# Optimization experiments

Measured on AMD Instinct MI355X. Metric: run time of the kernel, lower is better.

The kernel has to match this reference:

```python
import math
import jax
import jax.numpy as jnp
from jax import lax
import numpy as np

D_MODEL = 1024
BATCH = 32
SEQ = 256
DEPTH = 4
DEC_BATCH = 8
DEC_SEQ = 2048
PAST_LEN = 512

GRID_W = 64
N_MIXERS = 3
LAYER_KIND = tuple(l % N_MIXERS for l in range(DEPTH))
LAYER_SLOT = tuple(LAYER_KIND[:l].count(LAYER_KIND[l]) for l in range(DEPTH))
N_DIFF = LAYER_KIND.count(0)
N_RET = LAYER_KIND.count(1)
N_HGRN = LAYER_KIND.count(2)

DA_HEADS = 8
DA_HEAD_DIM = 64
DA_V_DIM = 2 * DA_HEAD_DIM
DA_WIDTH = DA_HEADS * DA_V_DIM
DA_QK = 2 * DA_HEADS * DA_HEAD_DIM
DA_IN = 2 * DA_QK + 2 * DA_WIDTH
ROPE_BASE = 10000.0
Q_BLOCK = 128

RET_HEADS = 8
RET_DK = 128
RET_DV = 256
RET_WIDTH = RET_HEADS * RET_DV
RET_QK = RET_HEADS * RET_DK
RET_IN = 2 * RET_QK + 2 * RET_WIDTH

HG_HEADS = 8
HG_DK = 128
HG_DV = D_MODEL // HG_HEADS
HG_F = HG_HEADS * HG_DK
HG_WIDTH = HG_HEADS * HG_DV
HG_IN = 3 * HG_F + 2 * HG_WIDTH

CHUNK = 64
EPS = 1e-6


def rms_norm(x, gain=None):
    xf = x.astype(jnp.float32)
    y = xf * lax.rsqrt(jnp.mean(xf * xf, axis=-1, keepdims=True) + EPS)
    if gain is not None:
        y = y * gain.astype(jnp.float32)
    return y.astype(x.dtype)


def modulation(cvec, w, b):
    m = jax.nn.silu(cvec) @ w + b
    shift, scale, gate = jnp.split(m, 3, axis=-1)
    return shift[:, None, :], scale[:, None, :], gate[:, None, :]


def axial_rope(x):
    B, T, S, hd = x.shape
    rows = T // GRID_W
    row = jnp.repeat(jnp.arange(rows), GRID_W)
    col = jnp.broadcast_to(jnp.arange(GRID_W), (rows, GRID_W)).reshape(-1)
    n_pair = hd // 4
    inv = ROPE_BASE ** (-jnp.arange(n_pair, dtype=jnp.float32) / n_pair)
    ang = jnp.concatenate([row[:, None] * inv, col[:, None] * inv], axis=-1)
    cos = jnp.cos(ang)[None, :, None, :]
    sin = jnp.sin(ang)[None, :, None, :]
    xf = x.astype(jnp.float32).reshape(B, T, S, hd // 2, 2)
    x1, x2 = xf[..., 0], xf[..., 1]
    out = jnp.stack([x1 * cos - x2 * sin, x1 * sin + x2 * cos], axis=-1)
    return out.reshape(B, T, S, hd).astype(x.dtype)


def to_chunks(x):
    B, T = x.shape[:2]
    return jnp.moveaxis(x.reshape(B, T // CHUNK, CHUNK, *x.shape[2:]), 1, 0)


def from_chunks(x):
    n, B, C = x.shape[:3]
    return jnp.moveaxis(x, 0, 1).reshape(B, n * C, *x.shape[3:])


def diff_softmax_attend(q, k, v, lam):
    B, Tq, S, dh = q.shape
    H = S // 2
    nb = Tq // Q_BLOCK
    qb = jnp.moveaxis(q.reshape(B, nb, Q_BLOCK, S, dh), 1, 0)

    def block(qblk):
        s = jnp.einsum('bqsd,bksd->bsqk', qblk, k).astype(jnp.float32)
        p = jax.nn.softmax(s, axis=-1).reshape(B, H, 2, Q_BLOCK, -1)
        a = p[:, :, 0] - lam * p[:, :, 1]
        return jnp.einsum('bhqk,bkhe->bqhe', a.astype(v.dtype), v)

    o = lax.map(block, qb)
    return jnp.moveaxis(o, 0, 1).reshape(B, Tq, H, v.shape[-1])


def diff_attention(xn, w_in, w_out, lam_vec, sub_g, layer_idx, ctx_k=None, ctx_v=None):
    B, T, _ = xn.shape
    h = xn @ w_in
    q, k, v, g = jnp.split(h, [DA_QK, 2 * DA_QK, 2 * DA_QK + DA_WIDTH], axis=-1)
    q = q.reshape(B, T, 2 * DA_HEADS, DA_HEAD_DIM)
    k = k.reshape(B, T, 2 * DA_HEADS, DA_HEAD_DIM)
    v = v.reshape(B, T, DA_HEADS, DA_V_DIM)
    lam_init = 0.8 - 0.6 * math.exp(-0.3 * layer_idx)
    lf = lam_vec.astype(jnp.float32)
    lam = jnp.exp(jnp.sum(lf[0] * lf[1])) - jnp.exp(jnp.sum(lf[2] * lf[3])) + lam_init
    if ctx_k is None:
        keys, vals = k, v
    else:
        q = axial_rope(q)
        k = axial_rope(k)
        keys = jnp.concatenate([k, ctx_k.astype(k.dtype)], axis=1)
        vals = jnp.concatenate([v, ctx_v.astype(v.dtype)], axis=1)
    o = diff_softmax_attend(q * (DA_HEAD_DIM ** -0.5), keys, vals, lam)
    o = rms_norm(o, sub_g) * (1.0 - lam_init)
    y = (o.reshape(B, T, DA_WIDTH) * jax.nn.silu(g)) @ w_out
    return y, k, v


def retention_scan(q, k, v, log_g, s0):
    idx = jnp.arange(CHUNK, dtype=jnp.float32)
    diff = idx[:, None] - idx[None, :]
    causal = diff >= 0
    decay_mat = jnp.where(causal, jnp.exp(jnp.where(causal, diff, 0.0) * log_g[:, None, None]), 0.0)
    q_dec = jnp.exp((idx + 1.0)[:, None] * log_g[None, :])
    k_dec = jnp.exp((CHUNK - 1.0 - idx)[:, None] * log_g[None, :])
    chunk_dec = jnp.exp(CHUNK * log_g)[None, :, None, None]

    def step(S, inp):
        qc, kc, vc = inp
        sc = jnp.einsum('bthd,bshd->bhts', qc, kc) * decay_mat
        o = (jnp.einsum('bhts,bshe->bthe', sc, vc)
             + jnp.einsum('bthd,bhde->bthe', qc * q_dec[None, :, :, None], S))
        S = chunk_dec * S + jnp.einsum('bshd,bshe->bhde', kc * k_dec[None, :, :, None], vc)
        return S, o

    f32 = jnp.float32
    S, o = lax.scan(step, s0.astype(f32),
                    (to_chunks(q.astype(f32)), to_chunks(k.astype(f32)), to_chunks(v.astype(f32))))
    return from_chunks(o), S


def gla_scan(q, k, v, log_f, s0):
    idx = jnp.arange(CHUNK)
    causal = idx[:, None] >= idx[None, :]
    mid = CHUNK // 2

    def step(S, inp):
        qc, kc, vc, gc = inp
        b = lax.cumsum(gc, axis=1)
        ref = b[:, mid:mid + 1]
        sc = jnp.einsum('bthd,bshd->bhts', qc * jnp.exp(b - ref), kc * jnp.exp(ref - b))
        sc = jnp.where(causal, sc, 0.0)
        o = (jnp.einsum('bhts,bshe->bthe', sc, vc)
             + jnp.einsum('bthd,bhde->bthe', qc * jnp.exp(b), S))
        b_last = b[:, -1:]
        S = (jnp.exp(b_last[:, 0])[..., None] * S
             + jnp.einsum('bshd,bshe->bhde', kc * jnp.exp(b_last - b), vc))
        return S, o

    f32 = jnp.float32
    S, o = lax.scan(step, s0.astype(f32),
                    (to_chunks(q.astype(f32)), to_chunks(k.astype(f32)),
                     to_chunks(v.astype(f32)), to_chunks(log_f.astype(f32))))
    return from_chunks(o), S


def retention(xn, w_in, w_out, decay_param, s0=None):
    B, T, _ = xn.shape
    h = xn @ w_in
    q, k, v, g = jnp.split(h, [RET_QK, 2 * RET_QK, 2 * RET_QK + RET_WIDTH], axis=-1)
    q = q.reshape(B, T, RET_HEADS, RET_DK)
    k = k.reshape(B, T, RET_HEADS, RET_DK) * (RET_DK ** -0.5)
    v = v.reshape(B, T, RET_HEADS, RET_DV)
    log_g = jnp.log1p(-jnp.exp(decay_param.astype(jnp.float32)))
    if s0 is None:
        s0 = jnp.zeros((B, 2, RET_HEADS, RET_DK, RET_DV), jnp.float32)
    of, sf = retention_scan(q, k, v, log_g[0], s0[:, 0])
    ob, sb = retention_scan(q[:, ::-1], k[:, ::-1], v[:, ::-1], log_g[1], s0[:, 1])
    o = rms_norm(of + ob[:, ::-1]).astype(xn.dtype)
    y = (o.reshape(B, T, RET_WIDTH) * jax.nn.silu(g)) @ w_out
    return y, jnp.stack([sf, sb], axis=1)


def hgrn2(xn, w_in, w_out, lb_logits, norm_g, layer_idx, s0=None):
    B, T, _ = xn.shape
    h = xn @ w_in
    q, ff, fb, i, g = jnp.split(h, [HG_F, 2 * HG_F, 3 * HG_F, 3 * HG_F + HG_WIDTH], axis=-1)
    sm = jax.nn.softmax(lb_logits.astype(jnp.float32), axis=1)
    lb = lax.cumsum(sm, axis=1)[:, layer_idx] - sm[:, 0]

    def gates(fl, lbd):
        f = lbd + (1.0 - lbd) * jax.nn.sigmoid(fl.astype(jnp.float32))
        shp = (B, T, HG_HEADS, HG_DK)
        return jnp.log(f).reshape(shp), (1.0 - f).reshape(shp)

    q = jax.nn.silu(q).reshape(B, T, HG_HEADS, HG_DK)
    i = i.reshape(B, T, HG_HEADS, HG_DV)
    gf, kf = gates(ff, lb[0])
    gb, kb = gates(fb, lb[1])
    if s0 is None:
        s0 = jnp.zeros((B, 2, HG_HEADS, HG_DK, HG_DV), jnp.float32)
    of, sf = gla_scan(q, kf, i, gf, s0[:, 0])
    ob, sb = gla_scan(q[:, ::-1], kb[:, ::-1], i[:, ::-1], gb[:, ::-1], s0[:, 1])
    o = rms_norm(of + ob[:, ::-1], norm_g).astype(xn.dtype)
    y = (o.reshape(B, T, HG_WIDTH) * jax.nn.silu(g)) @ w_out
    return y, jnp.stack([sf, sb], axis=1)


def setup_inputs(seed: int = 0) -> dict:
    key = jax.random.key(seed)
    ks = jax.random.split(key, 24)
    f32 = jnp.float32
    D = D_MODEL

    def nrm(k, shape, s):
        return jax.random.normal(k, shape, f32) * s

    ret_base = jnp.asarray(np.log(2.0 ** (-5.0 - np.arange(RET_HEADS))), dtype=f32)
    return {
        'x_prompt': nrm(ks[0], (BATCH, SEQ, D), 1.0),
        'x_sample': nrm(ks[1], (DEC_BATCH, DEC_SEQ, D), 1.0),
        'cache_k': nrm(ks[2], (DEC_BATCH, N_DIFF, PAST_LEN, 2 * DA_HEADS, DA_HEAD_DIM), 1.0),
        'cache_v': nrm(ks[3], (DEC_BATCH, N_DIFF, PAST_LEN, DA_HEADS, DA_V_DIM), 1.0),
        'state_ret': nrm(ks[4], (DEC_BATCH, N_RET, 2, RET_HEADS, RET_DK, RET_DV), 0.5),
        'state_hgrn': nrm(ks[5], (DEC_BATCH, N_HGRN, 2, HG_HEADS, HG_DK, HG_DV), 0.5),
        'c': nrm(ks[6], (DEC_BATCH, D), 1.0),
        'c_ctx': nrm(ks[7], (D,), 1.0),
        'w_mod': nrm(ks[8], (DEPTH, D, 3 * D), 0.5 * D ** -0.5),
        'b_mod': nrm(ks[9], (DEPTH, 3 * D), 0.02),
        'g_pre': 1.0 + nrm(ks[10], (DEPTH, D), 0.05),
        'g_post': 1.0 + nrm(ks[11], (DEPTH, D), 0.05),
        'da_w_in': nrm(ks[12], (N_DIFF, D, DA_IN), D ** -0.5),
        'da_w_out': nrm(ks[13], (N_DIFF, DA_WIDTH, D), DA_WIDTH ** -0.5),
        'da_lambda': nrm(ks[14], (N_DIFF, 4, DA_HEAD_DIM), 0.1),
        'da_subln': 1.0 + nrm(ks[15], (N_DIFF, DA_V_DIM), 0.05),
        'ret_w_in': nrm(ks[16], (N_RET, D, RET_IN), D ** -0.5),
        'ret_w_out': nrm(ks[17], (N_RET, RET_WIDTH, D), RET_WIDTH ** -0.5),
        'ret_decay': ret_base + nrm(ks[18], (N_RET, 2, RET_HEADS), 0.05),
        'hg_w_in': nrm(ks[19], (N_HGRN, D, HG_IN), D ** -0.5),
        'hg_w_out': nrm(ks[20], (N_HGRN, HG_WIDTH, D), HG_WIDTH ** -0.5),
        'hg_lb': nrm(ks[21], (2, DEPTH, HG_F), 0.1),
        'hg_norm': 1.0 + nrm(ks[22], (N_HGRN, HG_DV), 0.05),
    }


def reference(x_prompt, x_sample, cache_k, cache_v, state_ret, state_hgrn, c, c_ctx,
              w_mod, b_mod, g_pre, g_post,
              da_w_in, da_w_out, da_lambda, da_subln,
              ret_w_in, ret_w_out, ret_decay,
              hg_w_in, hg_w_out, hg_lb, hg_norm):
    xp, xs = x_prompt, x_sample
    new_k, new_v, new_r, new_h = [], [], [], []
    for l in range(DEPTH):
        kind = LAYER_KIND[l]
        j = LAYER_SLOT[l]
        sh_p, sc_p, ga_p = modulation(c_ctx[None, :], w_mod[l], b_mod[l])
        sh_s, sc_s, ga_s = modulation(c, w_mod[l], b_mod[l])
        hp = rms_norm(xp, g_pre[l]) * (1.0 + sc_p) + sh_p
        hs = rms_norm(xs, g_pre[l]) * (1.0 + sc_s) + sh_s
        if kind == 0:
            yp, kp, vp = diff_attention(hp, da_w_in[j], da_w_out[j], da_lambda[j], da_subln[j], l)
            ys, _, _ = diff_attention(hs, da_w_in[j], da_w_out[j], da_lambda[j], da_subln[j], l,
                                      cache_k[:, j], cache_v[:, j])
            new_k.append(kp)
            new_v.append(vp)
        elif kind == 1:
# ... rest of the reference not shown
```

## Files before the change

kernel.hip:

```cpp
#include <hip/hip_runtime.h>
#include <hip/hip_cooperative_groups.h>
#include <cstdint>
#include <cstdio>
namespace cg = cooperative_groups;

#ifndef ONE_LAUNCH
#define ONE_LAUNCH 1
#endif

typedef unsigned short bf16_t;
typedef short bf16x8 __attribute__((ext_vector_type(8)));
typedef float f32x4 __attribute__((ext_vector_type(4)));

#define NTHR 512
#define HTID ((int)(threadIdx.x & 255))
#define HALFID ((int)(threadIdx.x >> 8))
#define VBID ((int)(blockIdx.x * 2 + (threadIdx.x >> 8)))
#define VGDIM ((int)(gridDim.x * 2))
#define HALF_LDS 74816
#define MIB ((size_t)1 << 20)
#define NPH 23
#define LDS_BYTES (2 * HALF_LDS)
#define LDS_SLOT 74752
#define MISC_CTR (MISC_ROPE + 524288)
// ... 298 lines not shown
        v = (f32x4){a0, a1, a2, a3};
      }
      if (n < 1024) {
        *(uint2*)(R0 + (size_t)m * 1024 + n) = make_uint2(pack2(v[0] * QSCALE, v[1] * QSCALE), pack2(v[2] * QSCALE, v[3] * QSCALE));
      } else {
        const int c = n - 1024;
        const uint2 pk = make_uint2(pack2(v[0], v[1]), pack2(v[2], v[3]));
        if (smp) {
          *(uint2*)(R0 + 64 * MIB / 2 + ((size_t)b * 2560 + t) * 1024 + c) = pk;
        } else {
          *(f32x4*)(p.out + OUT_CK + ((size_t)((b * 2 + slot) * 256 + t)) * 1024 + c) = v;
          *(uint2*)(R0 + 48 * MIB / 2 + (size_t)m * 1024 + c) = pk;
        }
      }
    } else {
      *(uint2*)(R0 + 160 * MIB / 2 + (size_t)m * 1024 + (n - 3072)) = make_uint2(pack2(silu_f(v[0]), silu_f(v[1])), pack2(silu_f(v[2]), silu_f(v[3])));
    }
  } else if (mode == GM_IN_RET_QKV) {
    if (n < 1024) *(uint2*)(R0 + (size_t)m * 1024 + n) = make_uint2(pack2(v[0], v[1]), pack2(v[2], v[3]));
    else if (n < 2048) { const float s = 0.08838834764831845f; *(uint2*)(R0 + PLANE_E + (size_t)m * 1024 + (n - 1024)) = make_uint2(pack2(v[0] * s, v[1] * s), pack2(v[2] * s, v[3] * s)); }
    else *(uint2*)(R0 + 2 * PLANE_E + (size_t)m * 2048 + (n - 2048)) = make_uint2(pack2(v[0], v[1]), pack2(v[2], v[3]));
  } else if (mode == GM_IN_RET_G) {
    *(uint2*)(R0 + (size_t)m * 2048 + n) = make_uint2(pack2(silu_f(v[0]), silu_f(v[1])), pack2(silu_f(v[2]), silu_f(v[3])));
  } else {
    if (n < 1024 || n >= 4096) v = (f32x4){silu_f(v[0]), silu_f(v[1]), silu_f(v[2]), silu_f(v[3])};
    *(uint2*)(R0 + (size_t)(n >> 10) * PLANE_E + (size_t)m * 1024 + (n & 1023)) = make_uint2(pack2(v[0], v[1]), pack2(v[2], v[3]));
  }
}

__device__ __forceinline__ void epi_da_v(const Params& p, int slot, int m, int n, f32x4 v) {
  bf16_t* R0 = (bf16_t*)p.ws;
  const int c = n - 2048, hh = c >> 7, e = c & 127;
  const uint2 pk = make_uint2(pack2(v[0], v[1]), pack2(v[2], v[3]));
  if (m >= 8192) {
    const int ms = m - 8192, b = ms >> 11, t = ms & 2047;
    *(uint2*)(R0 + 120 * MIB / 2 + ((size_t)((b * 8 + hh) * 128 + e)) * 2560 + t) = pk;
  } else {
    const int b = m >> 8, t = m & 255;
    float* o = p.out + OUT_CV + ((size_t)((b * 2 + slot) * 256 + t)) * 1024 + c;
    o[0] = v[0]; o[1024] = v[1]; o[2048] = v[2]; o[3072] = v[3];
    *(uint2*)(R0 + 104 * MIB / 2 + ((size_t)((b * 8 + hh) * 128 + e)) * 256 + t) = pk;
  }
}

__device__ __forceinline__ void gemm_phase(const Params& p, int l, int mode, unsigned char* lds, int phid) {
  const LayerInfo L = layer_info(p, l);
  bf16_t* R0 = (bf16_t*)p.ws;
  const bf16_t *Ap, *As, *Bt;
  int K, N;
  if (mode == GM_OUT) {
    K = L.WIDTH; N = 1024; Bt = (const bf16_t*)(p.ws + OFF_WOUT);
    const bf16_t* base = R0 + (L.kind == 0 ? 160 * MIB / 2 : (L.kind == 1 ? 4 * PLANE_E : 5 * PLANE_E));
    Ap = base; As = base + (size_t)8192 * K;
  } else {
    K = 1024; Ap = (const bf16_t*)(p.ws + OFF_HP); As = hs_ptr(p, l);
    Bt = (const bf16_t*)(p.ws + OFF_WIN) + (mode == GM_IN_RET_G ? (size_t)4096 * 1024 : 0);
    N = (mode == GM_IN_DA || mode == GM_IN_RET_QKV) ? 4096 : (mode == GM_IN_RET_G ? 2048 : 5120);
  }
  const int ntn = N >> 8, ntiles = 96 * ntn;
  const int extra = (mode == GM_IN_DA) ? 3072 : 0;
  const int tid = threadIdx.x, lane = tid & 63, wid = tid >> 6, wm = wid >> 2, wn = wid & 3, lr = lane & 15, lg = lane >> 4;
  const int G = gridDim.x;
  const bool swz = (G & 7) == 0;
  const int xcd = blockIdx.x & 7, snn = ntn >> 2, nst = 12 * snn;
  const int q0 = swz ? (int)(blockIdx.x >> 3) : (int)blockIdx.x, qstep = swz ? (G >> 3) : G;
  const int qlen = swz ? 32 * ((nst - xcd + 7) >> 3) : ntiles;
#define GEMM_TILE_OF(qq, m0_, n0_)                                                   \
  {                                                                                    \
    int it_ = (qq);                                                                    \
    if (swz) {                                                                         \
      const int st_ = xcd + 8 * ((qq) >> 5), tin_ = (qq) & 31;                         \
      const int smt_ = st_ / snn, snt_ = st_ - smt_ * snn;                             \
      it_ = (smt_ * 8 + (tin_ >> 2)) * ntn + snt_ * 4 + (tin_ & 3);                    \
    }                                                                                  \
    const int mt_ = it_ / ntn;                                                         \
    m0_ = mt_ * 256; n0_ = (it_ - mt_ * ntn) * 256;                                    \
  }
  bool pre = false;
  for (int q = q0; q < qlen; q += qstep) {
    int m0, n0;
    GEMM_TILE_OF(q, m0, n0)
    const bf16_t* A = m0 < 8192 ? Ap + (size_t)m0 * K : As + (size_t)(m0 - 8192) * K;
    const bf16_t* B = Bt + (size_t)n0 * K;
    const bool hasn = q + qstep < qlen;
    const bf16_t *An = A, *Bn = B;
    if (hasn) {
      int m1, n1;
      GEMM_TILE_OF(q + qstep, m1, n1)
      An = m1 < 8192 ? Ap + (size_t)m1 * K : As + (size_t)(m1 - 8192) * K;
      Bn = Bt + (size_t)n1 * K;
    }
    {
      f32x4 acc[8][4];
      if (mode == GM_IN_DA && n0 >= 2048 && n0 < 3072) {
        gemm_tile_compute<false>(A, B, K, lds, acc, pre, An, Bn, hasn);
#pragma unroll
        for (int mi = 0; mi < 8; ++mi)
#pragma unroll
          for (int ni = 0; ni < 4; ++ni)
            epi_da_v(p, L.slot, m0 + wm * 128 + mi * 16 + 4 * lg, n0 + wn * 64 + ni * 16 + lr, acc[mi][ni]);
      } else {
        gemm_tile_compute<true>(A, B, K, lds, acc, pre, An, Bn, hasn);
#pragma unroll
        for (int mi = 0; mi < 8; ++mi)
#pragma unroll
          for (int ni = 0; ni < 4; ++ni)
            epi_swapped(p, mode, L.slot, L.kind, m0 + wm * 128 + mi * 16 + lr, n0 + wn * 64 + ni * 16 + 4 * lg, acc[mi][ni]);
      }
    }
    pre = hasn;
  }
#undef GEMM_TILE_OF
  if (extra) { asm volatile("s_waitcnt vmcnt(0)" ::: "memory"); __syncthreads(); }
  for (int ci = VBID; ci < extra; ci += VGDIM) {
    {
      if (ci < 2048) {
        const int idx = (ci * 256 + HTID) * 8;
        const int b = idx >> 19, rem = idx & 524287, tp = rem >> 10, c = rem & 1023;
        const float* src = p.in[2] + ((size_t)((b * 2 + L.slot) * 512 + tp)) * 1024 + c;
        const float4 u0 = *(const float4*)src, u1 = *(const float4*)(src + 4);
        *(uint4*)(R0 + 64 * MIB / 2 + ((size_t)b * 2560 + 2048 + tp) * 1024 + c) = make_uint4(pack2(u0.x, u0.y), pack2(u0.z, u0.w), pack2(u1.x, u1.y), pack2(u1.z, u1.w));
      } else {
        const int i2 = ci - 2048;
        const int b = i2 >> 7, hh = (i2 >> 4) & 7, tt = (i2 >> 1) & 7, et = i2 & 1;
        convT_tile(p.in[3] + ((size_t)((b * 2 + L.slot) * 512 + tt * 64)) * 1024 + hh * 128 + et * 64, 1024,
                   R0 + 120 * MIB / 2 + ((size_t)((b * 8 + hh) * 128 + et * 64)) * 2560 + 2048 + tt * 64, 2560, lds + HALFID * HALF_LDS);
      }
    }
  }
}

__device__ __forceinline__ void attn_phase(const Params& p, int l, unsigned char* lds, const bool dry, int phid) {
  const int slot = l == 3 ? 1 : 0;
  const float lam_init = 0.8f - 0.6f * expf(-0.3f * (float)l);
  const int tid = threadIdx.x, lane = tid & 63, w = tid >> 6, lr = lane & 15, lg = lane >> 4;
  float lam;
  {
    const float* lf = p.in[14] + slot * 256;
    const float a = wave_sum(lf[lane] * lf[64 + lane]);
    const float b2 = wave_sum(lf[128 + lane] * lf[192 + lane]);
    lam = expf(a) - expf(b2) + lam_init;
  }
  bf16_t* R0 = (bf16_t*)p.ws;
  const float* subg = p.in[15] + slot * 128;
  for (int item = blockIdx.x; item < 1536; item += gridDim.x) {
    int grp, b, h, qt;
    if (item < 1024) { grp = 1; b = item >> 7; h = (item >> 4) & 7; qt = item & 15; }
    else { const int i2 = item - 1024; grp = 0; b = i2 >> 4; h = (i2 >> 1) & 7; qt = i2 & 1; }
    const int nkeys = grp ? 2560 : 256, ntile = nkeys >> 6;
    const int mq = (grp ? 8192 + b * 2048 : b * 256) + qt * 128 + w * 16 + lr;
    const bf16_t* Kg = grp ? R0 + 64 * MIB / 2 + (size_t)b * 2560 * 1024 + h * 128 : R0 + 48 * MIB / 2 + (size_t)b * 256 * 1024 + h * 128;
    const bf16_t* Vg = grp ? R0 + 120 * MIB / 2 + (size_t)(b * 8 + h) * 128 * 2560 : R0 + 104 * MIB / 2 + (size_t)(b * 8 + h) * 128 * 256;
    bf16x8 qf[2][2];
#pragma unroll
    for (int sub = 0; sub < 2; ++sub)
#pragma unroll
      for (int ks = 0; ks < 2; ++ks) qf[sub][ks] = *(const bf16x8*)(R0 + (size_t)mq * 1024 + h * 128 + sub * 64 + ks * 32 + lg * 8);
    LAS unsigned char* l3 = (LAS unsigned char*)lds;
    const int wu = __builtin_amdgcn_readfirstlane(w);
    int koff[2], voff[2];
#pragma unroll
    for (int j = 0; j < 2; ++j) {
      const int kr = (wu * 2 + j) * 4 + (lane >> 4);
      koff[j] = kr * 1024 + (((lane & 15) ^ (kr & 15)) << 3);
      const int er = (wu * 2 + j) * 8 + (lane >> 3);
      voff[j] = er * nkeys + (((lane & 7) ^ ((er >> 1) & 7)) << 3);
    }
#define ATT_STAGE_K(s, key0)                                                                                  \
  {                                                                                                           \
    _Pragma("unroll") for (int j = 0; j < 2; ++j)                                                             \
      __builtin_amdgcn_global_load_lds((const unsigned*)(Kg + (size_t)(key0) * 1024 + koff[j]), (LAS unsigned*)(l3 + (s) * 32768 + (wu * 2 + j) * 1024), 16, 0, 0); \
  }
#define ATT_STAGE_V(s, key0)                                                                                  \
  {                                                                                                           \
    _Pragma("unroll") for (int j = 0; j < 2; ++j)                                                             \
      __builtin_amdgcn_global_load_lds((const unsigned*)(Vg + (key0) + voff[j]), (LAS unsigned*)(l3 + (s) * 32768 + 16384 + (wu * 2 + j) * 1024), 16, 0, 0); \
  }
    const int xl = lg ^ lr;
    const int vsw = (lr >> 1) & 7;
    const int vlo = lr * 128 + ((((lg >> 1)) ^ vsw) << 4) + (lg & 1) * 8;
    float mx[2] = {-1e30f, -1e30f}, ls[2] = {0.f, 0.f};
    f32x4 o0[8], o1[8];
#pragma unroll
    for (int et = 0; et < 8; ++et) { o0[et] = (f32x4){0.f, 0.f, 0.f, 0.f}; o1[et] = (f32x4){0.f, 0.f, 0.f, 0.f}; }
    ATT_STAGE_K(0, 0);
    ATT_STAGE_V(0, 0);
    asm volatile("s_waitcnt vmcnt(0)" ::: "memory");
    __syncthreads();
    for (int kt = 0; kt < ntile; ++kt) {
      if (kt + 1 < ntile) { ATT_STAGE_K((kt + 1) & 1, (kt + 1) * 64); ATT_STAGE_V((kt + 1) & 1, (kt + 1) * 64); }
      const unsigned char* ks_ = lds + (kt & 1) * 32768 + lr * 256;
      const unsigned char* vs_ = lds + (kt & 1) * 32768 + 16384;
#pragma unroll
      for (int k2 = 0; k2 < 2; ++k2) {
        bf16x8 kfr[8];
        uint2 vlo_[8], vhi_[8];
#pragma unroll
        for (int sub = 0; sub < 2; ++sub)
#pragma unroll
          for (int nn = 0; nn < 2; ++nn)
#pragma unroll
            for (int ks = 0; ks < 2; ++ks)
              kfr[sub * 4 + nn * 2 + ks] = *(const bf16x8*)(ks_ + (2 * k2 + nn) * 4096 + ((xl ^ (sub * 8 + ks * 4)) << 4));
#pragma unroll
        for (int et = 0; et < 8; ++et) {
          vlo_[et] = *(const uint2*)(vs_ + et * 2048 + (vlo ^ (k2 << 6)));
          vhi_[et] = *(const uint2*)(vs_ + et * 2048 + (vlo ^ (k2 << 6) ^ 32));
        }
        SB;
        f32x4 s[2][2];
#pragma unroll
        for (int sub = 0; sub < 2; ++sub)
#pragma unroll
          for (int nn = 0; nn < 2; ++nn) {
            s[sub][nn] = MFMA(kfr[sub * 4 + nn * 2], qf[sub][0], ((f32x4){0.f, 0.f, 0.f, 0.f}));
            s[sub][nn] = MFMA(kfr[sub * 4 + nn * 2 + 1], qf[sub][1], s[sub][nn]);
          }
        SB;
        bf16x8 pf[2];
        float tmx[2];
#pragma unroll
        for (int sub = 0; sub < 2; ++sub) {
          float tm = fmaxf(fmaxf(fmaxf(s[sub][0][0], s[sub][0][1]), fmaxf(s[sub][0][2], s[sub][0][3])), fmaxf(fmaxf(s[sub][1][0], s[sub][1][1]), fmaxf(s[sub][1][2], s[sub][1][3])));
          tm = fmaxf(tm, __shfl_xor(tm, 16));
          tm = fmaxf(tm, __shfl_xor(tm, 32));
          tmx[sub] = tm;
        }
        if (__any((tmx[0] > mx[0] + 8.f) || (tmx[1] > mx[1] + 8.f))) {
#pragma unroll
          for (int sub = 0; sub < 2; ++sub) {
            const float mn = (tmx[sub] > mx[sub] + 8.f) ? tmx[sub] : mx[sub];
            const float sc = __builtin_amdgcn_exp2f(mx[sub] - mn);
            mx[sub] = mn;
            ls[sub] *= sc;
#pragma unroll
            for (int et = 0; et < 8; ++et) {
              if (sub == 0) { o0[et][0] *= sc; o0[et][1] *= sc; o0[et][2] *= sc; o0[et][3] *= sc; }
              else { o1[et][0] *= sc; o1[et][1] *= sc; o1[et][2] *= sc; o1[et][3] *= sc; }
            }
          }
        }
#pragma unroll
        for (int sub = 0; sub < 2; ++sub) {
          unsigned pw[4];
          float acc = 0.f;
#pragma unroll
          for (int nn = 0; nn < 2; ++nn) {
            float a[4];
#pragma unroll
            for (int r = 0; r < 4; ++r) { a[r] = __builtin_amdgcn_exp2f(s[sub][nn][r] - mx[sub]); acc += a[r]; }
            pw[nn * 2] = pack2(a[0], a[1]);
            pw[nn * 2 + 1] = pack2(a[2], a[3]);
          }
          ls[sub] += acc;
          union { unsigned u[4]; bf16x8 v; } cp;
          cp.u[0] = pw[0]; cp.u[1] = pw[1]; cp.u[2] = pw[2]; cp.u[3] = pw[3];
          pf[sub] = cp.v;
        }
        SB;
#pragma unroll
        for (int et = 0; et < 8; ++et) {
          union { unsigned u[4]; bf16x8 v; } cv;
          cv.u[0] = vlo_[et].x; cv.u[1] = vlo_[et].y; cv.u[2] = vhi_[et].x; cv.u[3] = vhi_[et].y;
          o0[et] = MFMA(cv.v, pf[0], o0[et]);
          o1[et] = MFMA(cv.v, pf[1], o1[et]);
        }
        SB;
      }
      asm volatile("s_waitcnt vmcnt(0)" ::: "memory");
      __syncthreads();
    }
    f32x4 o[8];
    {
      float t0 = ls[0], t1 = ls[1];
      t0 += __shfl_xor(t0, 16); t0 += __shfl_xor(t0, 32);
      t1 += __shfl_xor(t1, 16); t1 += __shfl_xor(t1, 32);
      const float c1 = 1.f / t0, c2 = lam / t1;
#pragma unroll
      for (int et = 0; et < 8; ++et)
#pragma unroll
        for (int r = 0; r < 4; ++r) o[et][r] = o0[et][r] * c1 - o1[et][r] * c2;
    }
#undef ATT_STAGE_K
#undef ATT_STAGE_V
    float ss = 0.f;
#pragma unroll
    for (int et = 0; et < 8; ++et)
#pragma unroll
      for (int r = 0; r < 4; ++r) ss += o[et][r] * o[et][r];
    ss += __shfl_xor(ss, 16);
    ss += __shfl_xor(ss, 32);
    const float rs = rsqrtf(ss * (1.f / 128.f) + 1e-6f) * (1.f - lam_init);
    bf16_t* gp = R0 + 160 * MIB / 2 + (size_t)mq * 1024 + h * 128;
#pragma unroll
    for (int et = 0; et < 8; ++et) {
      const int e0 = 16 * et + 4 * lg;
      const uint2 g = *(const uint2*)(gp + e0);
      const float4 sg = *(const float4*)(subg + e0);
      const float v0 = o[et][0] * rs * sg.x * lo_f(g.x), v1 = o[et][1] * rs * sg.y * hi_f(g.x);
      const float v2 = o[et][2] * rs * sg.z * lo_f(g.y), v3 = o[et][3] * rs * sg.w * hi_f(g.y);
      if (!dry) *(uint2*)(gp + e0) = make_uint2(pack2(v0, v1), pack2(v2, v3));
    }
  }
}

template <int KIND, int DIR>
__device__ __forceinline__ void scan_item(const Params& p, int item, unsigned char* lds, const bool dry) {
  constexpr int DV = KIND == 1 ? 256 : 128, NSL = DV / 64, LDV = KIND == 1 ? 2048 : 1024;
  const int tid = HTID, lane = tid & 63, w = tid >> 6, lr = lane & 15, lg = lane >> 4;
  int grp, b, h, sl;
  {
    int it = item;
    if (it < 64 * NSL) grp = 1; else { grp = 0; it -= 64 * NSL; }
    sl = it % NSL; h = (it / NSL) & 7; b = it / (NSL * 8);
  }
  const int T = grp ? 2048 : 256, nch = T >> 6;
  const size_t mbase = grp ? (size_t)8192 + (size_t)b * 2048 : (size_t)b * 256;
  bf16_t* R0 = (bf16_t*)p.ws;
  const bf16_t* Qg = R0 + mbase * 1024 + h * 128;
  const bf16_t* Kg = R0 + (KIND == 1 ? PLANE_E : (DIR ? 2 * PLANE_E : PLANE_E)) + mbase * 1024 + h * 128;
  const bf16_t* Vg = R0 + (KIND == 1 ? 2 * PLANE_E : 3 * PLANE_E) + mbase * LDV + h * DV + sl * 64;
  bf16_t* Og = R0 + (KIND == 1 ? 4 * PLANE_E : 5 * PLANE_E) + mbase * LDV + h * DV + sl * 64;
  unsigned char* Qs = lds;
  unsigned char* X = lds + 17408;
  unsigned char* Vt = lds + 35840;
  unsigned char* StS = lds + 45056;
  unsigned char* Pm = lds + 62464;
  float* xch = (float*)(lds + 71680);
  float* blA = xch + 512;
  float* erA = xch + 640;
  const int dp = tid & 63, tq = tid >> 6, r0 = tq * 16, d0 = dp * 2;
  float cst0, cst1;
  if (KIND == 1) { cst0 = cst1 = log1pf(-expf(p.in[18][DIR * 8 + h])); }
  else {
    const float* lbp = p.in[21] + DIR * 4096 + h * 128 + d0;
    {
      const float x0 = lbp[0], x1 = lbp[1024], x2 = lbp[2048], x3 = lbp[3072];
      const float m = fmaxf(fmaxf(x0, x1), fmaxf(x2, x3));
      const float e0 = expf(x0 - m), e1 = expf(x1 - m), e2 = expf(x2 - m), e3 = expf(x3 - m);
      cst0 = (e1 + e2) / (e0 + e1 + e2 + e3);
    }
    {
      const float x0 = lbp[1], x1 = lbp[1025], x2 = lbp[2049], x3 = lbp[3073];
      const float m = fmaxf(fmaxf(x0, x1), fmaxf(x2, x3));
      const float e0 = expf(x0 - m), e1 = expf(x1 - m), e2 = expf(x2 - m), e3 = expf(x3 - m);
      cst1 = (e1 + e2) / (e0 + e1 + e2 + e3);
    }
  }
  f32x4 S[8];
  if (grp) {
    const float* s0 = (KIND == 1 ? p.in[4] : p.in[5]) + ((size_t)((b * 2 + DIR) * 8 + h) * 128) * DV + sl * 64 + 16 * w + lr + (size_t)(4 * lg) * DV;
    asm volatile("" : "+v"(s0));
#pragma unroll
    for (int dt = 0; dt < 8; ++dt)
#pragma unroll
      for (int r = 0; r < 4; ++r) S[dt][r] = s0[(16 * dt + r) * DV];
  } else {
#pragma unroll
    for (int dt = 0; dt < 8; ++dt) S[dt] = (f32x4){0.f, 0.f, 0.f, 0.f};
  }
  unsigned qv[16], kv[16], vv[8];
  const int ve2 = tid & 31, vq = tid >> 5;
  const int qoff = r0 * 512 + dp;
  const int voff = (8 * vq) * (LDV / 2) + ve2;
  const unsigned* Qg32 = (const unsigned*)Qg;
  const unsigned* Kg32 = (const unsigned*)Kg;
  const unsigned* Vg32 = (const unsigned*)Vg;
#define SCAN_ISSUE(c)                                                                                   \
  {                                                                                                     \
    const unsigned* q_ = Qg32 + (size_t)(c) * (64 * 512) + qoff;                                        \
    const unsigned* k_ = Kg32 + (size_t)(c) * (64 * 512) + qoff;                                        \
    const unsigned* v_ = Vg32 + (size_t)(c) * (64 * (LDV / 2)) + voff;                                  \
    asm volatile("" : "+v"(q_), "+v"(k_), "+v"(v_));                                                    \
    _Pragma("unroll") for (int i = 0; i < 16; ++i) { qv[i] = q_[i * 512]; kv[i] = k_[i * 512]; }        \
    _Pragma("unroll") for (int i = 0; i < 8; ++i) vv[i] = v_[i * (LDV / 2)];                            \
  }
  SCAN_ISSUE(DIR ? nch - 1 : 0);
  for (int ci = 0; ci < nch; ++ci) {
    const int c = DIR ? nch - 1 - ci : ci;
    float tot0 = 0.f, tot1 = 0.f;
    if (KIND == 1) { tot0 = tot1 = 16.f * cst0; }
    else {
#pragma unroll
      for (int i = 0; i < 16; ++i) {
        const float s0_ = 1.f / (1.f + __expf(-lo_f(kv[i]))), s1_ = 1.f / (1.f + __expf(-hi_f(kv[i])));
        tot0 += __logf(cst0 + (1.f - cst0) * s0_);
        tot1 += __logf(cst1 + (1.f - cst1) * s1_);
      }
    }
    *(float2*)(xch + tq * 128 + d0) = make_float2(tot0, tot1);
    __syncthreads();
    const float2 t0 = *(const float2*)(xch + d0), t1 = *(const float2*)(xch + 128 + d0), t2 = *(const float2*)(xch + 256 + d0), t3 = *(const float2*)(xch + 384 + d0);
    const float blast0 = (t0.x + t1.x) + (t2.x + t3.x), blast1 = (t0.y + t1.y) + (t2.y + t3.y);
    float ref0, ref1, run0, run1;
    if (DIR == 0) {
      ref0 = t0.x + t1.x; ref1 = t0.y + t1.y;
      run0 = (tq > 0 ? t0.x : 0.f) + (tq > 1 ? t1.x : 0.f) + (tq > 2 ? t2.x : 0.f);
      run1 = (tq > 0 ? t0.y : 0.f) + (tq > 1 ? t1.y : 0.f) + (tq > 2 ? t2.y : 0.f);
    } else {
      ref0 = t2.x + t3.x; ref1 = t2.y + t3.y;
      run0 = (tq < 3 ? t3.x : 0.f) + (tq < 2 ? t2.x : 0.f) + (tq < 1 ? t1.x : 0.f);
      run1 = (tq < 3 ? t3.y : 0.f) + (tq < 2 ? t2.y : 0.f) + (tq < 1 ? t1.y : 0.f);
    }
    unsigned ktp0[8], ktp1[8];
#pragma unroll
    for (int jj = 0; jj < 8; ++jj) {
      const int j = DIR ? 7 - jj : jj;
      float ka[2], kb[2];
#pragma unroll
      for (int hh = 0; hh < 2; ++hh) {
        const int i = 2 * j + (DIR ? 1 - hh : hh);
        float g0, g1, k0, k1;
        if (KIND == 1) { g0 = g1 = cst0; k0 = lo_f(kv[i]); k1 = hi_f(kv[i]); }
        else {
          const float s0_ = 1.f / (1.f + __expf(-lo_f(kv[i]))), s1_ = 1.f / (1.f + __expf(-hi_f(kv[i])));
          g0 = __logf(cst0 + (1.f - cst0) * s0_); g1 = __logf(cst1 + (1.f - cst1) * s1_);
          k0 = (1.f - cst0) * (1.f - s0_); k1 = (1.f - cst1) * (1.f - s1_);
        }
        run0 += g0; run1 += g1;
        *(unsigned*)(Qs + (r0 + i) * 272 + d0 * 2) = pack2(lo_f(qv[i]) * __expf(run0 - ref0), hi_f(qv[i]) * __expf(run1 - ref1));
        *(unsigned*)(X + (r0 + i) * 272 + d0 * 2) = pack2(k0 * __expf(ref0 - run0), k1 * __expf(ref1 - run1));
        ka[i & 1] = k0 * __expf(blast0 - run0);
        kb[i & 1] = k1 * __expf(blast1 - run1);
      }
      ktp0[j] = pack2(ka[0], ka[1]);
      ktp1[j] = pack2(kb[0], kb[1]);
    }
    if (tq == 0) { *(float2*)(blA + d0) = make_float2(__expf(blast0), __expf(blast1)); *(float2*)(erA + d0) = make_float2(__expf(ref0), __expf(ref1)); }
    {
      const unsigned a0 = (vv[0] & 0xffffu) | (vv[1] << 16), a1 = (vv[2] & 0xffffu) | (vv[3] << 16), a2 = (vv[4] & 0xffffu) | (vv[5] << 16), a3 = (vv[6] & 0xffffu) | (vv[7] << 16);
      const unsigned b0 = (vv[0] >> 16) | (vv[1] & 0xffff0000u), b1 = (vv[2] >> 16) | (vv[3] & 0xffff0000u), b2 = (vv[4] >> 16) | (vv[5] & 0xffff0000u), b3 = (vv[6] >> 16) | (vv[7] & 0xffff0000u);
      *(uint4*)(Vt + (2 * ve2) * 144 + vq * 16) = make_uint4(a0, a1, a2, a3);
      *(uint4*)(Vt + (2 * ve2 + 1) * 144 + vq * 16) = make_uint4(b0, b1, b2, b3);
    }
    if (ci + 1 < nch) { SCAN_ISSUE(DIR ? c - 1 : c + 1); }
    __syncthreads();
#pragma unroll
    for (int dt = 0; dt < 8; ++dt) {
      const float4 er4 = *(const float4*)(erA + 16 * dt + 4 * lg);
      *(uint2*)(StS + (16 * w + lr) * 272 + (16 * dt + 4 * lg) * 2) = make_uint2(pack2(S[dt][0] * er4.x, S[dt][1] * er4.y), pack2(S[dt][2] * er4.z, S[dt][3] * er4.w));
    }
    bf16x8 qf[4];
#pragma unroll
    for (int ks = 0; ks < 4; ++ks) qf[ks] = *(const bf16x8*)(Qs + (16 * w + lr) * 272 + ks * 64 + lg * 16);
    uint2 pv[4];
    {
      const int t = 16 * w + lr;
#pragma unroll
      for (int st = 0; st < 4; ++st) {
        f32x4 s = (f32x4){0.f, 0.f, 0.f, 0.f};
#pragma unroll
        for (int ks = 0; ks < 4; ++ks) {
          const bf16x8 kf = *(const bf16x8*)(X + (16 * st + lr) * 272 + ks * 64 + lg * 16);
          s = MFMA(kf, qf[ks], s);
        }
        float v[4];
#pragma unroll
        for (int r = 0; r < 4; ++r) {
          const int si = 16 * st + 4 * lg + r;
          const bool keep = DIR ? (t <= si) : (t >= si);
          v[r] = keep ? s[r] : 0.f;
        }
        pv[st] = make_uint2(pack2(v[0], v[1]), pack2(v[2], v[3]));
      }
    }
    __syncthreads();
#pragma unroll
    for (int st = 0; st < 4; ++st) *(uint2*)(Pm + (16 * w + lr) * 144 + (16 * st + 4 * lg) * 2) = pv[st];
    *(uint4*)(X + d0 * 144 + r0 * 2) = make_uint4(ktp0[0], ktp0[1], ktp0[2], ktp0[3]);
    *(uint4*)(X + d0 * 144 + r0 * 2 + 16) = make_uint4(ktp0[4], ktp0[5], ktp0[6], ktp0[7]);
    *(uint4*)(X + (d0 + 1) * 144 + r0 * 2) = make_uint4(ktp1[0], ktp1[1], ktp1[2], ktp1[3]);
    *(uint4*)(X + (d0 + 1) * 144 + r0 * 2 + 16) = make_uint4(ktp1[4], ktp1[5], ktp1[6], ktp1[7]);
    __syncthreads();
    {
      bf16x8 pf[2];
#pragma unroll
      for (int ks = 0; ks < 2; ++ks) pf[ks] = *(const bf16x8*)(Pm + (16 * w + lr) * 144 + ks * 64 + lg * 16);
#pragma unroll
      for (int et = 0; et < 4; ++et) {
        f32x4 o = (f32x4){0.f, 0.f, 0.f, 0.f};
#pragma unroll
        for (int ks = 0; ks < 2; ++ks) {
          const bf16x8 vf = *(const bf16x8*)(Vt + (16 * et + lr) * 144 + ks * 64 + lg * 16);
          o = MFMA(vf, pf[ks], o);
        }
#pragma unroll
        for (int ks = 0; ks < 4; ++ks) {
          const bf16x8 sf = *(const bf16x8*)(StS + (16 * et + lr) * 272 + ks * 64 + lg * 16);
          o = MFMA(sf, qf[ks], o);
        }
        bf16_t* op = Og + (size_t)(c * 64 + 16 * w + lr) * LDV + 16 * et + 4 * lg;
        if (DIR) {
          const uint2 old = *(const uint2*)op;
          o[0] += lo_f(old.x); o[1] += hi_f(old.x); o[2] += lo_f(old.y); o[3] += hi_f(old.y);
        }
        if (!(DIR && dry)) *(uint2*)op = make_uint2(pack2(o[0], o[1]), pack2(o[2], o[3]));
      }
    }
    {
      bf16x8 vtf[2];
#pragma unroll
      for (int ks = 0; ks < 2; ++ks) vtf[ks] = *(const bf16x8*)(Vt + (16 * w + lr) * 144 + ks * 64 + lg * 16);
#pragma unroll
      for (int dt = 0; dt < 8; ++dt) {
        const float4 bl4 = *(const float4*)(blA + 16 * dt + 4 * lg);
        S[dt][0] *= bl4.x; S[dt][1] *= bl4.y; S[dt][2] *= bl4.z; S[dt][3] *= bl4.w;
#pragma unroll
        for (int ks = 0; ks < 2; ++ks) {
          const bf16x8 kf = *(const bf16x8*)(X + (16 * dt + lr) * 144 + ks * 64 + lg * 16);
          S[dt] = MFMA(kf, vtf[ks], S[dt]);
        }
      }
    }
    __syncthreads();
  }
#undef SCAN_ISSUE
  if (!grp) {
    float* so = p.out + (KIND == 1 ? OUT_SR : OUT_SH) + ((size_t)((b * 2 + DIR) * 8 + h) * 128) * DV + sl * 64 + 16 * w + lr + (size_t)(4 * lg) * DV;
    asm volatile("" : "+v"(so));
#pragma unroll
    for (int dt = 0; dt < 8; ++dt)
#pragma unroll
      for (int r = 0; r < 4; ++r) so[(16 * dt + r) * DV] = S[dt][r];
  }
}

template <int KIND, int DIR>
__device__ __forceinline__ void scan_phase(const Params& p, unsigned char* lds, const bool dry) {
  constexpr int NSL = (KIND == 1 ? 256 : 128) / 64;
  const int ns = 64 * NSL, npr = 256 * NSL;
  const int G = VGDIM, bid = VBID;
  int it, step, end = ns + npr;
  if (G > ns) {
    if (bid < ns) { it = bid; step = end; }
    else { it = ns + (bid - ns); step = G - ns; }
  } else { it = bid; step = G; }
  for (; it < end; it += step) scan_item<KIND, DIR>(p, it, lds, dry);
}

template <int KIND>
__device__ __forceinline__ void normgate_phase(const Params& p, const bool dry) {
  constexpr int NCH = KIND == 1 ? 4 : 2, DV = KIND == 1 ? 256 : 128, LD = KIND == 1 ? 2048 : 1024;
  const int tid = HTID, lane = tid & 63, w = tid >> 6;
  const int hh = lane >> 3, sub = lane & 7;
  bf16_t* R0 = (bf16_t*)p.ws;
  bf16_t* Ob = R0 + (KIND == 1 ? 4 * PLANE_E : 5 * PLANE_E) + hh * DV + sub * 8;
  const bf16_t* Gb = R0 + (KIND == 1 ? 0 : 4 * PLANE_E) + hh * DV + sub * 8;
  float gn[NCH][8];
#pragma unroll
  for (int j = 0; j < NCH; ++j)
#pragma unroll
    for (int i = 0; i < 8; ++i) gn[j][i] = (KIND == 1) ? 1.f : p.in[22][j * 64 + sub * 8 + i];
  for (int row = VBID * 4 + w; row < 24576; row += VGDIM * 4) {
    bf16_t* op = Ob + (size_t)row * LD;
    const bf16_t* gp = Gb + (size_t)row * LD;
    uint4 ov[NCH], gv[NCH];
#pragma unroll
    for (int j = 0; j < NCH; ++j) { ov[j] = *(const uint4*)(op + j * 64); gv[j] = *(const uint4*)(gp + j * 64); }
    float ss = 0.f;
#pragma unroll
    for (int j = 0; j < NCH; ++j) {
      const unsigned wv[4] = {ov[j].x, ov[j].y, ov[j].z, ov[j].w};
#pragma unroll
      for (int i = 0; i < 4; ++i) { const float a = lo_f(wv[i]), b2 = hi_f(wv[i]); ss += a * a + b2 * b2; }
    }
    ss += __shfl_xor(ss, 1);
    ss += __shfl_xor(ss, 2);
    ss += __shfl_xor(ss, 4);
    const float rs = rsqrtf(ss * (1.f / (float)DV) + 1e-6f);
#pragma unroll
    for (int j = 0; j < NCH; ++j) {
      const unsigned wv[4] = {ov[j].x, ov[j].y, ov[j].z, ov[j].w};
      const unsigned gw[4] = {gv[j].x, gv[j].y, gv[j].z, gv[j].w};
      unsigned r[4];
#pragma unroll
      for (int i = 0; i < 4; ++i)
        r[i] = pack2(lo_f(wv[i]) * rs * gn[j][2 * i] * lo_f(gw[i]), hi_f(wv[i]) * rs * gn[j][2 * i + 1] * hi_f(gw[i]));
      if (!dry) *(uint4*)(op + j * 64) = make_uint4(r[0], r[1], r[2], r[3]);
    }
  }
}

__device__ __forceinline__ void opaque_params(Params& q) {
  asm volatile("" : "+s"(q.out), "+s"(q.ws));
#pragma unroll
  for (int i = 0; i < 23; ++i) asm volatile("" : "+s"(q.in[i]));
}

struct BarState { unsigned* base; unsigned xcd, mycnt, nact, esub, etop; };
__device__ __forceinline__ void grid_barrier(BarState& b) {
  asm volatile("s_waitcnt vmcnt(0) lgkmcnt(0)" ::: "memory");
  __syncthreads();
  if (threadIdx.x == 0) {
    b.esub += b.mycnt; b.etop += b.nact;
    __builtin_amdgcn_fence(__ATOMIC_RELEASE, "agent");
    const unsigned old = __hip_atomic_fetch_add(b.base + 64 * b.xcd, 1u, __ATOMIC_RELAXED, __HIP_MEMORY_SCOPE_AGENT);
    if (old + 1u == b.esub) __hip_atomic_fetch_add(b.base + 512, 1u, __ATOMIC_RELAXED, __HIP_MEMORY_SCOPE_AGENT);
    while (__hip_atomic_load(b.base + 512, __ATOMIC_RELAXED, __HIP_MEMORY_SCOPE_AGENT) < b.etop) __builtin_amdgcn_s_sleep(1);
    __builtin_amdgcn_fence(__ATOMIC_ACQUIRE, "agent");
  }
  __syncthreads();
}
__device__ __forceinline__ void bar_census_post(BarState& b) {
  if (threadIdx.x == 0) __hip_atomic_fetch_add(b.base + 1024 + 64 * b.xcd, 1u, __ATOMIC_RELAXED, __HIP_MEMORY_SCOPE_AGENT);
}
__device__ __forceinline__ void bar_census_read(BarState& b) {
  if (threadIdx.x == 0) {
    unsigned n = 0;
    for (unsigned j = 0; j < 8; ++j) {
      const unsigned c = __hip_atomic_load(b.base + 1024 + 64 * j, __ATOMIC_RELAXED, __HIP_MEMORY_SCOPE_AGENT);
      n += (c != 0u);
      if (j == b.xcd) b.mycnt = c;
    }
    b.nact = n;
  }
}
#define GSYNC(n) { if ((n) == 0) { grid.sync(); bar_census_read(bst); } else grid_barrier(bst); }

#if defined(PH_ONLY)
#define PHASE(n, call) if (n == PH_ONLY) { const bool dry = false; call; }
#elif defined(REP_N)
#define PHASE(n, call) if (lo <= n && n < hi) { for (int rep = (n == REP_N ? 0 : 1); rep < 2; ++rep) { const bool dry = (rep == 0); call; if (!(fin && n + 1 == hi && rep == 1)) GSYNC(n) } }
#else
#define PHASE(n, call) if (lo <= n && n < hi) { const bool dry = false; call; if (!(fin && n + 1 == hi)) GSYNC(n) }
#endif

__device__ __forceinline__ void run_range(const Params& q, int lo, int hi, bool fin, cg::grid_group& grid, unsigned char* lds) {
  unsigned char* ldh = lds + HALFID * HALF_LDS;
  BarState bst; bst.base = (unsigned*)(q.ws + OFF_MISC + MISC_CTR); bst.xcd = xcc_id(); bst.mycnt = 0; bst.nact = 0; bst.esub = 0; bst.etop = 0;
  if (lo == 0) bar_census_post(bst);
  PHASE(0, phase0(q, ldh))
  PHASE(1, post_phase(q, -1, 0, ldh, dry))
  PHASE(2, gemm_phase(q, 0, GM_IN_DA, lds, 2))
  PHASE(3, attn_phase(q, 0, lds, dry, 3))
  PHASE(4, gemm_phase(q, 0, GM_OUT, lds, 4))
  PHASE(5, post_phase(q, 0, 1, ldh, dry))
  PHASE(6, gemm_phase(q, 1, GM_IN_RET_QKV, lds, 6))
  PHASE(7, (scan_phase<1, 0>(q, ldh, dry)))
  PHASE(8, (scan_phase<1, 1>(q, ldh, dry)))
  PHASE(9, gemm_phase(q, 1, GM_IN_RET_G, lds, 9))
  PHASE(10, normgate_phase<1>(q, dry))
  PHASE(11, gemm_phase(q, 1, GM_OUT, lds, 11))
  PHASE(12, post_phase(q, 1, 2, ldh, dry))
  PHASE(13, gemm_phase(q, 2, GM_IN_HG, lds, 13))
  PHASE(14, (scan_phase<2, 0>(q, ldh, dry)))
  PHASE(15, (scan_phase<2, 1>(q, ldh, dry)))
  PHASE(16, normgate_phase<2>(q, dry))
  PHASE(17, gemm_phase(q, 2, GM_OUT, lds, 17))
  PHASE(18, post_phase(q, 2, 3, ldh, dry))
  PHASE(19, gemm_phase(q, 3, GM_IN_DA, lds, 19))
  PHASE(20, attn_phase(q, 3, lds, dry, 20))
  PHASE(21, gemm_phase(q, 3, GM_OUT, lds, 21))
  PHASE(22, post_phase(q, 3, 4, ldh, dry))
}

__global__ void __launch_bounds__(NTHR, 2) mega_fwd(Params p) {
  extern __shared__ __attribute__((aligned(16))) unsigned char lds[];
  cg::grid_group grid = cg::this_grid();
  run_range(p, p.ph_lo, p.ph_hi, true, grid, lds);
}

extern "C" void kernel_launch(void* const* d_in, const int* in_sizes, int n_in, void* d_out, int out_size, void* d_ws, size_t ws_size, hipStream_t stream) {
  static int grid_blocks = 0;
  if (grid_blocks == 0) {
    int dev = 0, cus = 0, per_cu = 0;
    hipGetDevice(&dev);
    hipDeviceGetAttribute(&cus, hipDeviceAttributeMultiprocessorCount, dev);
    hipFuncSetAttribute((const void*)mega_fwd, hipFuncAttributeMaxDynamicSharedMemorySize, LDS_BYTES);
    hipOccupancyMaxActiveBlocksPerMultiprocessor(&per_cu, (const void*)mega_fwd, NTHR, LDS_BYTES);
    if (per_cu < 1) per_cu = 1;
    if (per_cu > 1) per_cu = 1;
    if (cus < 1) cus = 256;
    grid_blocks = cus * per_cu;
    (void)hipGetLastError();
    if (n_in != 23 || ws_size < WS_NEED) { fprintf(stderr, "kernel_launch: unexpected n_in %d / ws_size %zu (need %zu)\n", n_in, ws_size, (size_t)WS_NEED); }
  }
  hipMemsetAsync((unsigned char*)d_ws + OFF_MISC + MISC_CTR, 0, 8192, stream);
  Params p{};
  for (int i = 0; i < 23; ++i) p.in[i] = (const float*)d_in[i];
  p.out = (float*)d_out;
  p.ws = (unsigned char*)d_ws;
#if ONE_LAUNCH
  p.ph_lo = 0; p.ph_hi = NPH;
  void* args[] = {&p};
  hipError_t e = hipLaunchCooperativeKernel((const void*)mega_fwd, dim3(grid_blocks), dim3(NTHR), args, LDS_BYTES, stream);
  if (e != hipSuccess) fprintf(stderr, "cooperative launch failed: %s (grid %d)\n", hipGetErrorString(e), grid_blocks);
#else
  for (int ph = 0; ph < NPH; ++ph) {
    p.ph_lo = ph; p.ph_hi = ph + 1;
    hipLaunchKernelGGL(mega_fwd, dim3(grid_blocks), dim3(NTHR), LDS_BYTES, stream, p);
  }
#endif
}
```

Measured before the change: 4.341 ms.

## Run HGRN2 forward and backward scans concurrently via separate output buffer

The HGRN2 forward and backward scan phases are merged into one phase. Half of the virtual blocks run the forward direction and the other half the backward direction. The backward result is written to a scratch area carved out of the output cache buffers instead of being read-modify-written into the forward output. The normgate phase then adds the two partial outputs before normalisation. This removes one grid-wide barrier and the serial dependency between the two directions, at the cost of an extra read in normgate and reuse of output memory as scratch.

After: 4.102 ms. 1.06x faster.

```diff
diff --git a/kernel.hip b/kernel.hip
--- a/kernel.hip
+++ b/kernel.hip
@@ -624,6 +624,12 @@
       if (!dry) *(uint2*)(gp + e0) = make_uint2(pack2(v0, v1), pack2(v2, v3));
     }
   }
+}
+
+__device__ __forceinline__ bf16_t* hg_ob_row(const Params& p, int m) {
+  const int c = m >> 9;
+  float* base = c < 32 ? p.out + OUT_CK + (size_t)(c * 2 + 1) * 262144 : p.out + OUT_CV + (size_t)((c - 32) * 2 + 1) * 262144;
+  return (bf16_t*)base + (size_t)(m & 511) * 1024;
 }
 
 template <int KIND, int DIR>
@@ -798,6 +804,8 @@
       bf16x8 pf[2];
 #pragma unroll
       for (int ks = 0; ks < 2; ++ks) pf[ks] = *(const bf16x8*)(Pm + (16 * w + lr) * 144 + ks * 64 + lg * 16);
+      bf16_t* orow = (KIND == 2 && DIR) ? hg_ob_row(p, (int)mbase + c * 64 + 16 * w + lr) + h * DV + sl * 64 + 4 * lg
+                                        : Og + (size_t)(c * 64 + 16 * w + lr) * LDV + 4 * lg;
 #pragma unroll
       for (int et = 0; et < 4; ++et) {
         f32x4 o = (f32x4){0.f, 0.f, 0.f, 0.f};
@@ -811,12 +819,12 @@
           const bf16x8 sf = *(const bf16x8*)(StS + (16 * et + lr) * 272 + ks * 64 + lg * 16);
           o = MFMA(sf, qf[ks], o);
         }
-        bf16_t* op = Og + (size_t)(c * 64 + 16 * w + lr) * LDV + 16 * et + 4 * lg;
-        if (DIR) {
+        bf16_t* op = orow + 16 * et;
+        if (KIND == 1 && DIR) {
           const uint2 old = *(const uint2*)op;
           o[0] += lo_f(old.x); o[1] += hi_f(old.x); o[2] += lo_f(old.y); o[3] += hi_f(old.y);
         }
-        if (!(DIR && dry)) *(uint2*)op = make_uint2(pack2(o[0], o[1]), pack2(o[2], o[3]));
+        if (!(KIND == 1 && DIR && dry)) *(uint2*)op = make_uint2(pack2(o[0], o[1]), pack2(o[2], o[3]));
       }
     }
     {
@@ -860,6 +868,18 @@
   for (; it < end; it += step) scan_item<KIND, DIR>(p, it, lds, dry);
 }
 
+__device__ __forceinline__ void scan_phase_hg_both(const Params& p, unsigned char* lds, const bool dry) {
+  const int G = VGDIM >> 1, bid = VBID;
+  const int role = bid >= G;
+  const int rb = role ? bid - G : bid;
+  int it, step;
+  if (G > 128) {
+    if (rb < 128) { it = rb; step = 1 << 20; } else { it = rb; step = G - 128; }
+  } else { it = rb; step = G; }
+  if (role == 0) { for (; it < 640; it += step) scan_item<2, 0>(p, it, lds, dry); }
+  else           { for (; it < 640; it += step) scan_item<2, 1>(p, it, lds, dry); }
+}
+
 template <int KIND>
 __device__ __forceinline__ void normgate_phase(const Params& p, const bool dry) {
   constexpr int NCH = KIND == 1 ? 4 : 2, DV = KIND == 1 ? 256 : 128, LD = KIND == 1 ? 2048 : 1024;
@@ -879,6 +899,17 @@
     uint4 ov[NCH], gv[NCH];
 #pragma unroll
     for (int j = 0; j < NCH; ++j) { ov[j] = *(const uint4*)(op + j * 64); gv[j] = *(const uint4*)(gp + j * 64); }
+    if (KIND == 2) {
+      const bf16_t* bp = hg_ob_row(p, row) + hh * DV + sub * 8;
+#pragma unroll
+      for (int j = 0; j < NCH; ++j) {
+        const uint4 bv = *(const uint4*)(bp + j * 64);
+        ov[j].x = pack2(lo_f(ov[j].x) + lo_f(bv.x), hi_f(ov[j].x) + hi_f(bv.x));
+        ov[j].y = pack2(lo_f(ov[j].y) + lo_f(bv.y), hi_f(ov[j].y) + hi_f(bv.y));
+        ov[j].z = pack2(lo_f(ov[j].z) + lo_f(bv.z), hi_f(ov[j].z) + hi_f(bv.z));
+        ov[j].w = pack2(lo_f(ov[j].w) + lo_f(bv.w), hi_f(ov[j].w) + hi_f(bv.w));
+      }
+    }
     float ss = 0.f;
 #pragma unroll
     for (int j = 0; j < NCH; ++j) {
@@ -965,8 +996,7 @@
   PHASE(11, gemm_phase(q, 1, GM_OUT, lds, 11))
   PHASE(12, post_phase(q, 1, 2, ldh, dry))
   PHASE(13, gemm_phase(q, 2, GM_IN_HG, lds, 13))
-  PHASE(14, (scan_phase<2, 0>(q, ldh, dry)))
-  PHASE(15, (scan_phase<2, 1>(q, ldh, dry)))
+  PHASE(14, scan_phase_hg_both(q, ldh, dry))
   PHASE(16, normgate_phase<2>(q, dry))
   PHASE(17, gemm_phase(q, 2, GM_OUT, lds, 17))
   PHASE(18, post_phase(q, 2, 3, ldh, dry))
```
